# Kernel optimization log

Hardware: AMD Instinct MI355X
Metric: run time of the kernel (lower is better)

The kernel has to match this reference:

```python
import jax, jax.numpy as jnp
from jax import lax

D_MODEL = 1024
BATCH = 32
SEQ = 2048
DEPTH = 2
DEC_BATCH = 8
DEC_SEQ = 32
PAST_LEN = 2048

CHUNK = 64
N_MIXERS = 2
N_LAYERS_A = (DEPTH + 1) // 2
N_LAYERS_B = DEPTH // 2
EPS = 1e-6
NEG_INF = -1e30

A_HEADS = 16
A_HEAD_DIM = D_MODEL // A_HEADS
A_BAND_CHUNKS = 8
A_WINDOW = A_BAND_CHUNKS * CHUNK
REL_CLIP = 128

B_HEADS = 16
B_NOPE = 64
B_ROPE = 32
B_VDIM = 64
KV_LORA = 256
Q_LORA = 384
B_IN = Q_LORA + KV_LORA + B_ROPE + B_HEADS * B_VDIM
ROPE_THETA = 10000.0
Q_BLOCK = 128


def rms_norm(x, g):
    xf = x.astype(jnp.float32)
    y = xf * lax.rsqrt(jnp.mean(xf * xf, axis=-1, keepdims=True) + EPS)
    return (y * g.astype(jnp.float32)).astype(x.dtype)


def ada_norm(x, c, g, w_ada, b_ada):
    mod = jax.nn.silu(c) @ w_ada + b_ada
    shift, scale, gate = jnp.split(mod[:, None, :], 3, axis=-1)
    return rms_norm(x, g) * (1 + scale) + shift, gate


def rotary(x, pos):
    half = x.shape[-1] // 2
    inv = ROPE_THETA ** (-jnp.arange(half, dtype=jnp.float32) / half)
    ang = pos.astype(jnp.float32)[:, None] * inv[None, :]
    cos = jnp.cos(ang)[:, None, :]
    sin = jnp.sin(ang)[:, None, :]
    xf = x.astype(jnp.float32)
    x1, x2 = xf[..., :half], xf[..., half:]
    return jnp.concatenate([x1 * cos - x2 * sin, x2 * cos + x1 * sin], -1).astype(x.dtype)


def chunk_mask(qpos, kpos, n_prev):
    qc = (qpos // CHUNK)[:, None]
    kc = (kpos // CHUNK)[None, :]
    m = (kc <= qc) & (kpos[None, :] >= 0)
    if n_prev is not None:
        m = m & (kc >= qc - n_prev)
    return m


def rel_bias(table, qpos, kpos):
    rel = jnp.clip(qpos[:, None] - kpos[None, :], -REL_CLIP, REL_CLIP) + REL_CLIP
    return table[:, rel].astype(jnp.float32)


def attend(q, k, v, bias, mask, scale):
    s = jnp.einsum('bqhd,bkhd->bhqk', q, k).astype(jnp.float32) * scale
    if bias is not None:
        s = s + bias[None]
    s = jnp.where(mask[None, None], s, NEG_INF)
    p = jax.nn.softmax(s, axis=-1).astype(v.dtype)
    return jnp.einsum('bhqk,bkhd->bqhd', p, v)


def a_project(h, w_in, g_q, g_k):
    B, L, _ = h.shape
    q, k, v, z = jnp.split(h @ w_in, 4, axis=-1)
    q = rms_norm(q.reshape(B, L, A_HEADS, A_HEAD_DIM), g_q)
    k = rms_norm(k.reshape(B, L, A_HEADS, A_HEAD_DIM), g_k)
    v = v.reshape(B, L, A_HEADS, A_HEAD_DIM)
    return q, k, v, z


def a_prompt(h, w_in, g_q, g_k, table, w_out):
    B, S, _ = h.shape
    q, k, v, z = a_project(h, w_in, g_q, g_k)
    n_chunks = S // CHUNK
    pad = A_WINDOW
    band = A_WINDOW + CHUNK
    kp = jnp.pad(k, ((0, 0), (pad, 0), (0, 0), (0, 0)))
    vp = jnp.pad(v, ((0, 0), (pad, 0), (0, 0), (0, 0)))
    qc = q.reshape(B, n_chunks, CHUNK, A_HEADS, A_HEAD_DIM).transpose(1, 0, 2, 3, 4)
    q_off = jnp.arange(CHUNK, dtype=jnp.int32)
    k_off = jnp.arange(band, dtype=jnp.int32)
    scale = A_HEAD_DIM ** -0.5

    def one_chunk(args):
        ci, qi = args
        start = ci * CHUNK
        kb = lax.dynamic_slice_in_dim(kp, start, band, axis=1)
        vb = lax.dynamic_slice_in_dim(vp, start, band, axis=1)
        qpos = start + q_off
        kpos = start - pad + k_off
        return attend(qi, kb, vb, rel_bias(table, qpos, kpos),
                      chunk_mask(qpos, kpos, A_BAND_CHUNKS), scale)

    o = lax.map(one_chunk, (jnp.arange(n_chunks, dtype=jnp.int32), qc))
    o = o.transpose(1, 0, 2, 3, 4).reshape(B, S, A_HEADS * A_HEAD_DIM)
    y = (o * jax.nn.silu(z)) @ w_out
    rows = min(A_WINDOW, S)
    return y, k[:, S - rows:], v[:, S - rows:]


def a_sample(h, cache_k, cache_v, w_in, g_q, g_k, table, w_out):
    B, T, _ = h.shape
    q, k, v, z = a_project(h, w_in, g_q, g_k)
    n_cache = cache_k.shape[1]
    kk = jnp.concatenate([cache_k, k], axis=1)
    vv = jnp.concatenate([cache_v, v], axis=1)
    qpos = PAST_LEN + jnp.arange(T, dtype=jnp.int32)
    kpos = jnp.concatenate([PAST_LEN - n_cache + jnp.arange(n_cache, dtype=jnp.int32), qpos])
    o = attend(q, kk, vv, rel_bias(table, qpos, kpos),
               chunk_mask(qpos, kpos, A_BAND_CHUNKS), A_HEAD_DIM ** -0.5)
    y = (o.reshape(B, T, A_HEADS * A_HEAD_DIM) * jax.nn.silu(z)) @ w_out
    return y, k, v


def mla_inputs(h, pos, w_in, g_cq, w_uq, g_ckv, g_qn, g_qr, g_kr):
    B, L, _ = h.shape
    c_q, c_kv, k_r, z = jnp.split(h @ w_in, [Q_LORA, Q_LORA + KV_LORA, Q_LORA + KV_LORA + B_ROPE], axis=-1)
    q = (rms_norm(c_q, g_cq) @ w_uq).reshape(B, L, B_HEADS, B_NOPE + B_ROPE)
    q = jnp.concatenate([rms_norm(q[..., :B_NOPE], g_qn),
                         rotary(rms_norm(q[..., B_NOPE:], g_qr), pos)], axis=-1)
    c_kv = rms_norm(c_kv, g_ckv)
    k_r = rotary(rms_norm(k_r, g_kr)[:, :, None, :], pos)[:, :, 0, :]
    return q, c_kv, k_r, z


def mla_keys(c_kv, k_r, w_ukv, g_kn):
    B, L, _ = c_kv.shape
    kv = (c_kv @ w_ukv).reshape(B, L, B_HEADS, B_NOPE + B_VDIM)
    k = jnp.concatenate([rms_norm(kv[..., :B_NOPE], g_kn),
                         jnp.broadcast_to(k_r[:, :, None, :], (B, L, B_HEADS, B_ROPE))], axis=-1)
    return k, kv[..., B_NOPE:]


def b_prompt(h, w_in, g_cq, w_uq, g_ckv, w_ukv, g_qn, g_qr, g_kn, g_kr, w_out):
    B, S, _ = h.shape
    pos = jnp.arange(S, dtype=jnp.int32)
    q, c_kv, k_r, z = mla_inputs(h, pos, w_in, g_cq, w_uq, g_ckv, g_qn, g_qr, g_kr)
    k, v = mla_keys(c_kv, k_r, w_ukv, g_kn)
    n_blocks = S // Q_BLOCK
    qb = q.reshape(B, n_blocks, Q_BLOCK, B_HEADS, B_NOPE + B_ROPE).transpose(1, 0, 2, 3, 4)
    q_off = jnp.arange(Q_BLOCK, dtype=jnp.int32)
    scale = (B_NOPE + B_ROPE) ** -0.5

    def one_block(args):
        bi, qi = args
        qpos = bi * Q_BLOCK + q_off
        return attend(qi, k, v, None, chunk_mask(qpos, pos, None), scale)

    o = lax.map(one_block, (jnp.arange(n_blocks, dtype=jnp.int32), qb))
    o = o.transpose(1, 0, 2, 3, 4).reshape(B, S, B_HEADS * B_VDIM)
    y = (o * jax.nn.silu(z)) @ w_out
    return y, c_kv, k_r


def b_sample(h, cache_ckv, cache_kr, w_in, g_cq, w_uq, g_ckv, w_ukv, g_qn, g_qr, g_kn, g_kr, w_out):
    B, T, _ = h.shape
    qpos = PAST_LEN + jnp.arange(T, dtype=jnp.int32)
    q, c_kv, k_r, z = mla_inputs(h, qpos, w_in, g_cq, w_uq, g_ckv, g_qn, g_qr, g_kr)
    k, v = mla_keys(jnp.concatenate([cache_ckv, c_kv], axis=1),
                    jnp.concatenate([cache_kr, k_r], axis=1), w_ukv, g_kn)
    kpos = jnp.arange(PAST_LEN + T, dtype=jnp.int32)
    o = attend(q, k, v, None, chunk_mask(qpos, kpos, None), (B_NOPE + B_ROPE) ** -0.5)
    y = (o.reshape(B, T, B_HEADS * B_VDIM) * jax.nn.silu(z)) @ w_out
    return y, c_kv, k_r


def setup_inputs(seed: int = 0) -> dict:
    key = jax.random.key(seed)
    ks = jax.random.split(key, 32)
    f32 = jnp.float32

    def nrm(k, shape, s):
        return jax.random.normal(k, shape, f32) * s

    def gain(k, shape):
        return 1.0 + 0.02 * jax.random.normal(k, shape, f32)

    a_cache = min(A_WINDOW, PAST_LEN)
    D = D_MODEL
    return {
        "x_prompt": nrm(ks[0], (BATCH, SEQ, D), 1.0),
        "x_sample": nrm(ks[1], (DEC_BATCH, DEC_SEQ, D), 1.0),
        "cache_a_k": nrm(ks[2], (N_LAYERS_A, DEC_BATCH, a_cache, A_HEADS, A_HEAD_DIM), 1.0),
        "cache_a_v": nrm(ks[3], (N_LAYERS_A, DEC_BATCH, a_cache, A_HEADS, A_HEAD_DIM), 1.0),
        "cache_mla_ckv": nrm(ks[4], (N_LAYERS_B, DEC_BATCH, PAST_LEN, KV_LORA), 1.0),
        "cache_mla_krope": nrm(ks[5], (N_LAYERS_B, DEC_BATCH, PAST_LEN, B_ROPE), 1.0),
        "c_prompt": nrm(ks[6], (BATCH, D), 1.0),
        "c_sample": nrm(ks[7], (DEC_BATCH, D), 1.0),
        "norm_g": gain(ks[8], (DEPTH, D)),
        "ada_w": nrm(ks[9], (DEPTH, D, 3 * D), 0.5 * D ** -0.5),
        "ada_b": nrm(ks[10], (DEPTH, 3 * D), 0.02),
        "a_w_in": nrm(ks[11], (N_LAYERS_A, D, 4 * D), D ** -0.5),
        "a_g_q": gain(ks[12], (N_LAYERS_A, A_HEAD_DIM)),
        "a_g_k": gain(ks[13], (N_LAYERS_A, A_HEAD_DIM)),
        "a_rel_bias": nrm(ks[14], (N_LAYERS_A, A_HEADS, 2 * REL_CLIP + 1), 0.5),
        "a_w_out": nrm(ks[15], (N_LAYERS_A, D, D), D ** -0.5),
        "b_w_in": nrm(ks[16], (N_LAYERS_B, D, B_IN), D ** -0.5),
        "b_g_cq": gain(ks[17], (N_LAYERS_B, Q_LORA)),
        "b_w_uq": nrm(ks[18], (N_LAYERS_B, Q_LORA, B_HEADS * (B_NOPE + B_ROPE)), Q_LORA ** -0.5),
        "b_g_ckv": gain(ks[19], (N_LAYERS_B, KV_LORA)),
        "b_w_ukv": nrm(ks[20], (N_LAYERS_B, KV_LORA, B_HEADS * (B_NOPE + B_VDIM)), KV_LORA ** -0.5),
        "b_g_qn": gain(ks[21], (N_LAYERS_B, B_NOPE)),
        "b_g_qr": gain(ks[22], (N_LAYERS_B, B_ROPE)),
        "b_g_kn": gain(ks[23], (N_LAYERS_B, B_NOPE)),
        "b_g_kr": gain(ks[24], (N_LAYERS_B, B_ROPE)),
        "b_w_out": nrm(ks[25], (N_LAYERS_B, B_HEADS * B_VDIM, D), (B_HEADS * B_VDIM) ** -0.5),
    }


def reference(x_prompt, x_sample, cache_a_k, cache_a_v, cache_mla_ckv, cache_mla_krope,
              c_prompt, c_sample, norm_g, ada_w, ada_b,
# ... rest of the reference not shown
```

## Files before the change

kernel.hip:

```cpp
#include <hip/hip_runtime.h>
#include <hip/hip_cooperative_groups.h>
#include <cstdio>
#include <cstdint>
namespace cg = cooperative_groups;
#ifndef MULTI_LAUNCH
#define MULTI_LAUNCH 0
#endif
constexpr int DMODEL = 1024, NBP = 32, SEQ = 2048, NBS = 8, TS = 32;
constexpr int MP = NBP * SEQ;
constexpr int M1 = MP + NBS * TS;
constexpr int SA_STRIDE = 576;
constexpr int RA = MP + NBS * SA_STRIDE;
constexpr int SB_STRIDE = 2112;
constexpr int R2 = MP + NBS * SB_STRIDE;
constexpr float EPSN = 1e-6f;
constexpr float LOG2E = 1.4426950408889634f;
constexpr float QSCALE_A = 0.125f * LOG2E;
constexpr float QSCALE_B = 0.10206207261596575f * LOG2E;
namespace pg8 {
#define PG8_LAS __attribute__((address_space(3)))
typedef unsigned short bf16_t;
typedef short bf16x8 __attribute__((ext_vector_type(8)));
typedef float f32x4 __attribute__((ext_vector_type(4)));
typedef unsigned u32x4 __attribute__((ext_vector_type(4)));
// ... 175 lines not shown
#pragma unroll
                    for (int bj = 0; bj < 2; ++bj)
#pragma unroll
                        for (int n = 0; n < 2; ++n) v[bj][n] = v[bj][n] * g[bj][n] * r;
                } else if (sec == 3) {
#pragma unroll
                    for (int bj = 0; bj < 2; ++bj)
#pragma unroll
                        for (int n = 0; n < 2; ++n) v[bj][n] = silu4(v[bj][n]);
                }
                if (sec == 0 || sec == 3) {
                    bf16_t* d = (sec == 0 ? Q : Z) + (size_t)row * 1024 + cb;
#pragma unroll
                    for (int bj = 0; bj < 2; ++bj)
#pragma unroll
                        for (int n = 0; n < 2; ++n) *(u32x2*)(d + 32 * bj + 16 * n) = pk4(v[bj][n]);
                } else {
                    size_t drow; float* of = nullptr;
                    if (row < MP) { drow = (size_t)row; const int pos = row & (SEQ - 1); if (pos >= SEQ - 512) of = (sec == 1 ? okp : ovp) + ((size_t)((row >> 11) * 512 + pos - (SEQ - 512))) * 1024; }
                    else { const int rs = row - MP; drow = (size_t)MP + (size_t)(rs >> 5) * SA_STRIDE + 512 + (rs & 31); of = (sec == 1 ? oks : ovs) + (size_t)rs * 1024; }
                    bf16_t* d = (sec == 1 ? K : V) + drow * 1024 + cb;
#pragma unroll
                    for (int bj = 0; bj < 2; ++bj)
#pragma unroll
                        for (int n = 0; n < 2; ++n) { *(u32x2*)(d + 32 * bj + 16 * n) = pk4(v[bj][n]); if (of) *(f32x4*)(of + cb + 32 * bj + 16 * n) = v[bj][n]; }
                }
                asm volatile("" ::: "memory");
            }
    }
};
struct EpiRes {
    static constexpr bool PERM = false, AFTER_DRAIN = false;
    const float *xp, *xs; float *yp, *ys; const float* gate;
    __device__ __forceinline__ void operator()(const f32x4 (&acc)[2][2][4][2], const Unit& u, int wr, int wc, int fr, int fq) const {
        const int cb = u.pn * 256 + wc * 64 + 4 * fq;
#pragma unroll
        for (int ai = 0; ai < 2; ++ai)
#pragma unroll
            for (int m = 0; m < 4; ++m) {
                const int row = u.pm * BM + ai * HALF + wr * 64 + m * 16 + fr;
                const float* xi; float* yo; int bb;
                if (row < MP) { xi = xp + (size_t)row * 1024; yo = yp + (size_t)row * 1024; bb = row >> 11; }
                else { const int rs = row - MP; xi = xs + (size_t)rs * 1024; yo = ys + (size_t)rs * 1024; bb = NBP + (rs >> 5); }
                const float* gp = gate + (size_t)bb * 3072;
#pragma unroll
                for (int bj = 0; bj < 2; ++bj)
#pragma unroll
                    for (int n = 0; n < 2; ++n) { const int c = cb + 32 * bj + 16 * n; const f32x4 o = *(const f32x4*)(xi + c) + *(const f32x4*)(gp + c) * acc[ai][bj][m][n]; *(f32x4*)(yo + c) = o; }
                asm volatile("" ::: "memory");
            }
    }
};
struct EpiBin {
    static constexpr bool PERM = false, AFTER_DRAIN = false;
    bf16_t* Z; float* RAW;
    __device__ __forceinline__ void operator()(const f32x4 (&acc)[2][2][4][2], const Unit& u, int wr, int wc, int fr, int fq) const {
        const int cb = u.pn * 256 + wc * 64 + 4 * fq;
#pragma unroll
        for (int ai = 0; ai < 2; ++ai)
#pragma unroll
            for (int m = 0; m < 4; ++m) {
                const int row = u.pm * BM + ai * HALF + wr * 64 + m * 16 + fr;
#pragma unroll
                for (int bj = 0; bj < 2; ++bj)
#pragma unroll
                    for (int n = 0; n < 2; ++n) { const int c = cb + 32 * bj + 16 * n;
                        if (u.pn < 4) *(u32x2*)(Z + (size_t)row * 1024 + c) = pk4(silu4(acc[ai][bj][m][n]));
                        else *(f32x4*)(RAW + (size_t)row * 768 + (c - 1024)) = acc[ai][bj][m][n]; }
            }
    }
};
struct EpiUq {
    static constexpr bool PERM = false, AFTER_DRAIN = false;
    bf16_t* Q; const float *gqn, *gqr, *CS;
    __device__ __forceinline__ void operator()(const f32x4 (&acc)[2][2][4][2], const Unit& u, int wr, int wc, int fr, int fq) const {
        if (u.pn < 4) {
            const int head = u.pn * 4 + wc;
#pragma unroll
            for (int ai = 0; ai < 2; ++ai)
#pragma unroll
                for (int m = 0; m < 4; ++m) {
                    const int row = u.pm * BM + ai * HALF + wr * 64 + m * 16 + fr;
                    float s = (ssq4(acc[ai][0][m][0]) + ssq4(acc[ai][0][m][1])) + (ssq4(acc[ai][1][m][0]) + ssq4(acc[ai][1][m][1]));
                    s = red_fq(s);
                    const float r = rsqrtf(s * (1.f / 64.f) + EPSN) * QSCALE_B;
                    bf16_t* d = Q + (size_t)row * 1536 + head * 96 + 4 * fq;
#pragma unroll
                    for (int bj = 0; bj < 2; ++bj)
#pragma unroll
                        for (int n = 0; n < 2; ++n) *(u32x2*)(d + 32 * bj + 16 * n) = pk4(acc[ai][bj][m][n] * *(const f32x4*)(gqn + 32 * bj + 16 * n + 4 * fq) * r);
                    asm volatile("" ::: "memory");
                }
        } else {
#pragma unroll
            for (int ai = 0; ai < 2; ++ai)
#pragma unroll
                for (int m = 0; m < 4; ++m) {
                    const int row = u.pm * BM + ai * HALF + wr * 64 + m * 16 + fr;
                    const int pos = row < MP ? (row & (SEQ - 1)) : SEQ + ((row - MP) & 31);
#pragma unroll
                    for (int bj = 0; bj < 2; ++bj) {
// ... 149 lines not shown
#undef AT_QK
#undef AT_SMPV
#undef AT_TAKE
    if (active) {
        const float inv = 1.f / o2[0];
        const size_t ob = (size_t)qrow * 1024 + u.head * 64 + 4 * hi;
#pragma unroll
        for (int dblk = 0; dblk < 2; ++dblk)
#pragma unroll
            for (int g = 0; g < 4; ++g) {
                const u32x2 zz = *(const u32x2*)(Z + ob + 32 * dblk + 8 * g);
                const float z0 = __uint_as_float(zz.x << 16), z1 = __uint_as_float(zz.x & 0xffff0000u), z2 = __uint_as_float(zz.y << 16), z3 = __uint_as_float(zz.y & 0xffff0000u);
                const f32x16& o = dblk == 0 ? o0 : o1;
                u32x2 w; w.x = pg8::pkbf(o[4 * g + 0] * inv * z0, o[4 * g + 1] * inv * z1); w.y = pg8::pkbf(o[4 * g + 2] * inv * z2, o[4 * g + 3] * inv * z3);
                *(u32x2*)(U + ob + 32 * dblk + 8 * g) = w;
            }
    }
#undef AT_GLOAD
#undef AT_SWRITE
}
__device__ __forceinline__ bool prompt_unit(int k, int G, int bid, int& bh, int& qb) {
    if (G == 256) { if (k >= 16) return false; const int x = bid & 7, j = bid >> 3; bh = (4 * k + (j >> 3)) * 8 + x; qb = ((j & 7) + k) & 7; return true; }
    const int u = bid + k * G; if (u >= 4096) return false; bh = u >> 3; qb = u & 7; return true;
}
}
#define LAS __attribute__((address_space(3)))
typedef unsigned short bf16;
typedef unsigned v4u __attribute__((ext_vector_type(4)));
typedef unsigned v2u __attribute__((ext_vector_type(2)));
typedef float f32x4 __attribute__((ext_vector_type(4)));
constexpr size_t MiB = 1u << 20;
constexpr size_t WS_MOD = 0;
constexpr size_t MOD_BYTES = 2 * 40 * 3072 * 4;
constexpr size_t WS_CS = 1 * MiB;
constexpr size_t WS_W_AIN = 4 * MiB, WS_W_AOUT = 12 * MiB, WS_W_BIN = 14 * MiB, WS_W_UQ = 18 * MiB, WS_W_UKV = 20 * MiB, WS_W_BOUT = 22 * MiB;
constexpr size_t WS_H = 24 * MiB;
constexpr size_t WS_CKV = 153 * MiB;
constexpr size_t WS_KR = 194 * MiB;
constexpr size_t WS_X = 200 * MiB;
constexpr size_t WS_QA = WS_X, WS_KA = WS_X + 129 * MiB, WS_VA = WS_X + 267 * MiB, WS_ZA = WS_X + 405 * MiB;
constexpr size_t WS_ZB = WS_X, WS_RAW = WS_X + 129 * MiB, WS_QB = WS_RAW, WS_CQ = WS_X + 322 * MiB, WS_KN = WS_X + 371 * MiB, WS_VB = WS_X + 532 * MiB;
constexpr size_t WS_END = WS_X + 694 * MiB;
static_assert((size_t)M1 * 1024 * 2 <= 129 * MiB && (size_t)RA * 1024 * 2 <= 138 * MiB && (size_t)M1 * 768 * 4 <= 193 * MiB && (size_t)M1 * 384 * 2 <= 49 * MiB && (size_t)R2 * 1024 * 2 <= 161 * MiB, "ws map");
static_assert((size_t)R2 * 256 * 2 <= 41 * MiB && (size_t)R2 * 32 * 2 <= 6 * MiB && WS_ZA + 129 * MiB <= WS_END && WS_VB + 161 * MiB <= WS_END && WS_END <= 1024 * MiB, "ws map");
constexpr size_t O_YP = 0, O_YS = 67108864, O_AKP = 67371008, O_AVP = 84148224, O_AKS = 100925440, O_AVS = 101187584, O_CKVP = 101449728, O_KRP = 118226944, O_CKVS = 120324096, O_KRS = 120389632;
constexpr int LDS_TOTAL = 147456;
static_assert(at::LDS_BYTES <= LDS_TOTAL && pg8::STAGE_BYTES <= LDS_TOTAL, "LDS");

__device__ __forceinline__ float wave_sum(float v) {
#pragma unroll
    for (int o = 1; o < 64; o <<= 1) v += __shfl_xor(v, o);
    return v;
}
__device__ __forceinline__ unsigned pk2(float lo, float hi) { return pg8::pkbf(lo, hi); }
__device__ __forceinline__ int src_col(int gemm, int g) {
    const int lc = ((g >> 3) * 8 + (g & 3) * 2 + ((g >> 2) & 1)) * 32;
    switch (gemm) {
    case 2: if (lc < 1024) return 672 + lc; if (lc < 1408) return lc - 1024; if (lc < 1664) return 384 + (lc - 1408); if (lc < 1696) return 640 + (lc - 1664); return -1;
    case 3: if (lc < 1024) return (lc >> 6) * 96 + (lc & 63); return ((lc - 1024) >> 5) * 96 + 64;
    case 4: if (lc < 1024) return (lc >> 6) * 128 + (lc & 63); return ((lc - 1024) >> 6) * 128 + 64 + (lc & 63);
    default: return lc;
    }
}
__device__ __forceinline__ void transpose_item(const float* W, int K, int Nsrc, int sc, bf16* WT, int g, int k0, LAS float* scr, int lane) {
#pragma unroll 8
    for (int i = 0; i < 32; ++i) { const int kk = 2 * i + (lane >> 5); scr[kk * 33 + (lane & 31)] = sc >= 0 ? W[(size_t)(k0 + kk) * Nsrc + sc + (lane & 31)] : 0.f; }
    asm volatile("s_waitcnt lgkmcnt(0)" ::: "memory");
    const int c = lane & 7;
#pragma unroll
    for (int j = 0; j < 4; ++j) { const int n = (lane >> 3) + 8 * j; const LAS float* s = scr + (8 * c) * 33 + n;
        v4u o; o.x = pk2(s[0 * 33], s[1 * 33]); o.y = pk2(s[2 * 33], s[3 * 33]); o.z = pk2(s[4 * 33], s[5 * 33]); o.w = pk2(s[6 * 33], s[7 * 33]);
        *(v4u*)(WT + (size_t)(32 * g + n) * K + k0 + 8 * c) = o; }
    asm volatile("s_waitcnt lgkmcnt(0)" ::: "memory");
}
__device__ __forceinline__ void cvt8(const float* s, bf16* d) { const f32x4 a = *(const f32x4*)s, b = *(const f32x4*)(s + 4); v4u o; o.x = pk2(a[0], a[1]); o.y = pk2(a[2], a[3]); o.z = pk2(b[0], b[1]); o.w = pk2(b[2], b[3]); *(v4u*)d = o; }

struct Args { const float* in[26]; float* out; unsigned char* ws; int ph_lo, ph_hi; };

__device__ __forceinline__ void adanorm_rows(const float* xp, const float* xs, const float* g, const float* mod, bf16* H, int gw, int NGW, int lane) {
    for (int row = gw; row < M1; row += NGW) {
        const float* xr; int bb;
        if (row < MP) { xr = xp + (size_t)row * 1024; bb = row >> 11; } else { xr = xs + (size_t)(row - MP) * 1024; bb = NBP + ((row - MP) >> 5); }
        const float* md = mod + (size_t)bb * 3072;
        f32x4 v[4]; float s = 0.f;
#pragma unroll
        for (int j = 0; j < 4; ++j) { v[j] = *(const f32x4*)(xr + 4 * lane + 256 * j); s += pg8::ssq4(v[j]); }
        const float r = rsqrtf(wave_sum(s) * (1.f / 1024.f) + EPSN);
#pragma unroll
        for (int j = 0; j < 4; ++j) { const int c = 4 * lane + 256 * j;
            const f32x4 gg = *(const f32x4*)(g + c), sh = *(const f32x4*)(md + c), sc = *(const f32x4*)(md + 1024 + c);
            const f32x4 h = v[j] * r * gg * (sc + 1.f) + sh;
            v2u o; o.x = pk2(h[0], h[1]); o.y = pk2(h[2], h[3]); *(v2u*)(H + (size_t)row * 1024 + c) = o; }
    }
}

__global__ void __launch_bounds__(512, 2) hybrid_fwd(Args args) {
    extern __shared__ __attribute__((aligned(16))) unsigned char lds_raw[];
    LAS unsigned char* lds = (LAS unsigned char*)lds_raw;
    const int tid = threadIdx.x, lane = tid & 63, wave = __builtin_amdgcn_readfirstlane(tid >> 6);
    const int G = gridDim.x, bid = blockIdx.x;
    const int gw = bid * 8 + wave, NGW = G * 8;
    const int gt = bid * 512 + tid, NGT = G * 512;
    const int lo = args.ph_lo, hi = args.ph_hi;
#ifndef PHMASK
#define PHMASK 0x7ff
#endif
#ifndef PROBE_REP
#define PROBE_REP 0
#endif
#define REP(k) for (int rep_ = 0; rep_ < 1 + ((PROBE_REP >> (k)) & 1); ++rep_)
#define IN(k) (((PHMASK >> (k)) & 1) && lo <= (k) && (k) < hi)
typedef const __attribute__((address_space(4))) Args* KArgs;
#define PHASE_ARGS() KArgs A = (KArgs)__builtin_amdgcn_kernarg_segment_ptr(); asm volatile("" : "+s"(A)); unsigned char* ws = A->ws; float* out = A->out; (void)ws; (void)out
#define WSP(T, off) ((T*)(ws + (off)))
#define SEAM(k) do { if (IN(k) && IN((k) + 1)) { cg::this_grid().sync(); } } while (0)

    if (IN(0)) REP(0) {
        PHASE_ARGS();
        float* mod = WSP(float, WS_MOD); float* CS = WSP(float, WS_CS);
        bf16 *W_AIN = WSP(bf16, WS_W_AIN), *W_AOUT = WSP(bf16, WS_W_AOUT), *W_BIN = WSP(bf16, WS_W_BIN), *W_UQ = WSP(bf16, WS_W_UQ), *W_UKV = WSP(bf16, WS_W_UKV), *W_BOUT = WSP(bf16, WS_W_BOUT);
        bf16 *KA = WSP(bf16, WS_KA), *VA = WSP(bf16, WS_VA), *CKV = WSP(bf16, WS_CKV), *KR = WSP(bf16, WS_KR);
        {
            LAS float* scr = (LAS float*)(lds + wave * 10240);
            constexpr int I0 = 16 * 128, I1 = 16 * 32, I2 = 16 * 56, I3 = 6 * 48, I4 = 4 * 64, I5 = 16 * 32;
            for (int it = gw; it < I0 + I1 + I2 + I3 + I4 + I5; it += NGW) {
                int r = it;
                if (r < I0) { const int g = r % 128; transpose_item(A->in[11], 1024, 4096, src_col(0, g), W_AIN, g, (r / 128) * 64, scr, lane); continue; } r -= I0;
                if (r < I1) { const int g = r % 32; transpose_item(A->in[15], 1024, 1024, src_col(1, g), W_AOUT, g, (r / 32) * 64, scr, lane); continue; } r -= I1;
                if (r < I2) { const int g = r % 56; transpose_item(A->in[16], 1024, 1696, src_col(2, g), W_BIN, g, (r / 56) * 64, scr, lane); continue; } r -= I2;
                if (r < I3) { const int g = r % 48; transpose_item(A->in[18], 384, 1536, src_col(3, g), W_UQ, g, (r / 48) * 64, scr, lane); continue; } r -= I3;
                if (r < I4) { const int g = r % 64; transpose_item(A->in[20], 256, 2048, src_col(4, g), W_UKV, g, (r / 64) * 64, scr, lane); continue; } r -= I4;
                { const int g = r % 32; transpose_item(A->in[25], 1024, 1024, src_col(5, g), W_BOUT, g, (r / 32) * 64, scr, lane); }
            }
        }
        for (int it = bid; it < 2 * 48; it += G) {
            const int l = it / 48, jb = it % 48;
            LAS float* sl = (LAS float*)(lds + wave * 10240);
            float acc[40];
#pragma unroll
            for (int b = 0; b < 40; ++b) acc[b] = 0.f;
            for (int pass = 0; pass < 2; ++pass) {
                const int k0 = (wave + 8 * pass) * 64;
                for (int e = lane; e < 40 * 64; e += 64) { const int bb = e >> 6, k = e & 63; const float c = bb < NBP ? A->in[6][(size_t)bb * 1024 + k0 + k] : A->in[7][(size_t)(bb - NBP) * 1024 + k0 + k]; sl[e] = c / (1.f + __expf(-c)); }
                asm volatile("s_waitcnt lgkmcnt(0)" ::: "memory");
                const float* W = A->in[9] + (size_t)l * 1024 * 3072 + (size_t)k0 * 3072 + jb * 64 + lane;
                for (int k = 0; k < 64; k += 4) {
                    const float w0 = W[(size_t)k * 3072], w1 = W[(size_t)(k + 1) * 3072], w2 = W[(size_t)(k + 2) * 3072], w3 = W[(size_t)(k + 3) * 3072];
#pragma unroll
                    for (int b = 0; b < 40; ++b) { const f32x4 sv = *(const LAS f32x4*)(sl + b * 64 + k); acc[b] += (sv[0] * w0 + sv[1] * w1) + (sv[2] * w2 + sv[3] * w3); }
                }
                asm volatile("s_waitcnt lgkmcnt(0)" ::: "memory");
            }
            __syncthreads();
            LAS float* red = (LAS float*)lds;
#pragma unroll
            for (int b = 0; b < 40; ++b) red[(wave * 40 + b) * 64 + lane] = acc[b];
            __syncthreads();
            for (int e = tid; e < 40 * 64; e += 512) { const int b = e >> 6, j = e & 63; float sum = A->in[10][(size_t)l * 3072 + jb * 64 + j];
#pragma unroll
                for (int w = 0; w < 8; ++w) sum += red[(w * 40 + b) * 64 + j];
                mod[((size_t)l * 40 + b) * 3072 + jb * 64 + j] = sum; }
            __syncthreads();
        }
        for (int i = gt; i < NBS * SA_STRIDE * 128; i += NGT) {
            const int c8 = i & 127, rr = (i >> 7) % SA_STRIDE, bs = (i >> 7) / SA_STRIDE;
            const size_t d = ((size_t)MP + (size_t)bs * SA_STRIDE + rr) * 1024 + c8 * 8;
            if (rr < 512) { const size_t s = ((size_t)bs * 512 + rr) * 1024 + c8 * 8; cvt8(A->in[2] + s, KA + d); cvt8(A->in[3] + s, VA + d); }
            else if (rr >= 544) { *(v4u*)(KA + d) = (v4u){0, 0, 0, 0}; *(v4u*)(VA + d) = (v4u){0, 0, 0, 0}; }
        }
        for (int i = gt; i < NBS * SB_STRIDE * 32; i += NGT) {
            const int c8 = i & 31, rr = (i >> 5) % SB_STRIDE, bs = (i >> 5) / SB_STRIDE;
            const size_t d = ((size_t)MP + (size_t)bs * SB_STRIDE + rr) * 256 + c8 * 8;
            if (rr < 2048) cvt8(A->in[4] + ((size_t)bs * 2048 + rr) * 256 + c8 * 8, CKV + d);
            else if (rr >= 2080) *(v4u*)(CKV + d) = (v4u){0, 0, 0, 0};
        }
        for (int i = gt; i < NBS * SB_STRIDE * 4; i += NGT) {
            const int c8 = i & 3, rr = (i >> 2) % SB_STRIDE, bs = (i >> 2) / SB_STRIDE;
            const size_t d = ((size_t)MP + (size_t)bs * SB_STRIDE + rr) * 32 + c8 * 8;
            if (rr < 2048) cvt8(A->in[5] + ((size_t)bs * 2048 + rr) * 32 + c8 * 8, KR + d);
            else if (rr >= 2080) *(v4u*)(KR + d) = (v4u){0, 0, 0, 0};
        }
        for (int i = gt; i < 2112 * 16; i += NGT) {
            const int pos = i >> 4, k = i & 15;
            const float inv = exp2f(-(float)k * (13.287712379549449f / 16.f));
            const float ang = (float)pos * inv;
            const double tr = (double)ang * 0.15915494309189535;
            const float fr = (float)(tr - floor(tr + 0.5));
            CS[pos * 32 + k] = __builtin_amdgcn_cosf(fr); CS[pos * 32 + 16 + k] = __builtin_amdgcn_sinf(fr);
        }
    }
    SEAM(0);
    if (IN(1)) REP(1) { PHASE_ARGS(); adanorm_rows(A->in[0], A->in[1], A->in[8], WSP(float, WS_MOD), WSP(bf16, WS_H), gw, NGW, lane); }
    SEAM(1);
    if (IN(2)) REP(2) {
        PHASE_ARGS();
        int Kop = 1024; asm volatile("" : "+s"(Kop)); pg8::Gemm g{WSP(bf16, WS_H), WSP(bf16, WS_W_AIN), M1, 4096, Kop}; pg8::StaticOrder S; S.init(M1, 4096, G, bid);
        pg8::EpiAin E{WSP(bf16, WS_QA), WSP(bf16, WS_KA), WSP(bf16, WS_VA), WSP(bf16, WS_ZA), A->in[12], A->in[13], out + O_AKP, out + O_AVP, out + O_AKS, out + O_AVS};
        pg8::gemm_phase<pg8::EpiAin, pg8::StaticOrder, true, true>(lds, g, S, E);
    }
    SEAM(2);
    if (IN(3)) REP(3) {
        PHASE_ARGS();
        bf16 *QA = WSP(bf16, WS_QA), *KA = WSP(bf16, WS_KA), *VA = WSP(bf16, WS_VA), *ZA = WSP(bf16, WS_ZA), *H = WSP(bf16, WS_H); const float* tblp = A->in[14];
        __syncthreads();
        { int bh, qb;
          for (int k = 0; at::prompt_unit(k, G, bid, bh, qb); ++k) {
            at::AttnUnit a; const int b = bh >> 4, c0 = 4 * qb, tf = c0 > 8 ? c0 - 8 : 0;
            a.qrow0 = b * SEQ + 256 * qb; a.nq = 256; a.krow0 = b * SEQ + 64 * tf; a.nt = c0 + 3 - tf + 1; a.lastvalid = 64; a.head = bh & 15; a.c0 = c0; a.tf = tf;
            at::attn_unit<false>(lds, a, QA, KA, nullptr, VA, ZA, H, tblp);
          } }
        for (int s = bid; s < 128; s += G) {
            at::AttnUnit a; const int bs = s >> 4;
            a.qrow0 = MP + bs * TS; a.nq = 32; a.krow0 = MP + bs * SA_STRIDE; a.nt = 9; a.lastvalid = 32; a.head = s & 15; a.c0 = 8; a.tf = 0;
            at::attn_unit<false>(lds, a, QA, KA, nullptr, VA, ZA, H, tblp);
        }
    }
    SEAM(3);
    if (IN(4)) REP(4) {
        PHASE_ARGS();
        int Kop = 1024; asm volatile("" : "+s"(Kop)); pg8::Gemm g{WSP(bf16, WS_H), WSP(bf16, WS_W_AOUT), M1, 1024, Kop}; pg8::StaticOrder S; S.init(M1, 1024, G, bid);
        pg8::EpiRes E{A->in[0], A->in[1], out + O_YP, out + O_YS, WSP(float, WS_MOD) + 2048};
        pg8::gemm_phase<pg8::EpiRes, pg8::StaticOrder, true, true>(lds, g, S, E);
    }
    SEAM(4);
    if (IN(5)) REP(5) { PHASE_ARGS(); adanorm_rows(out + O_YP, out + O_YS, A->in[8] + 1024, WSP(float, WS_MOD) + 40 * 3072, WSP(bf16, WS_H), gw, NGW, lane); }
    SEAM(5);
    if (IN(6)) REP(6) {
        PHASE_ARGS();
        int Kop = 1024; asm volatile("" : "+s"(Kop)); pg8::Gemm g{WSP(bf16, WS_H), WSP(bf16, WS_W_BIN), M1, 1792, Kop}; pg8::StaticOrder S; S.init(M1, 1792, G, bid);
        pg8::EpiBin E{WSP(bf16, WS_ZB), WSP(float, WS_RAW)};
        pg8::gemm_phase<pg8::EpiBin, pg8::StaticOrder, true, true>(lds, g, S, E);
    }
    SEAM(6);
    if (IN(7)) REP(7) {
        PHASE_ARGS();
        const float* RAW = WSP(float, WS_RAW); const float* CS = WSP(float, WS_CS); bf16 *CQ = WSP(bf16, WS_CQ), *CKV = WSP(bf16, WS_CKV), *KR = WSP(bf16, WS_KR);
        const float *gcq = A->in[17], *gckv = A->in[19], *gkr = A->in[24];
        for (int row = gw; row < M1; row += NGW) {
            const float* rw = RAW + (size_t)row * 768;
            int pos; size_t drow, orow;
            if (row < MP) { pos = row & (SEQ - 1); drow = (size_t)row; orow = (size_t)row; }
            else { const int rs = row - MP; pos = SEQ + (rs & 31); drow = (size_t)MP + (size_t)(rs >> 5) * SB_STRIDE + 2048 + (rs & 31); orow = (size_t)rs; }
            float* ockv = (row < MP ? out + O_CKVP : out + O_CKVS) + orow * 256;
            float* okr = (row < MP ? out + O_KRP : out + O_KRS) + orow * 32;
            float q[6]; float s = 0.f;
#pragma unroll
            for (int j = 0; j < 6; ++j) { q[j] = rw[lane + 64 * j]; s += q[j] * q[j]; }
            float r = rsqrtf(wave_sum(s) * (1.f / 384.f) + EPSN);
#pragma unroll
            for (int j = 0; j < 6; ++j) { const float v = q[j] * r * gcq[lane + 64 * j]; const unsigned b = pk2(v, 0.f); CQ[(size_t)row * 384 + lane + 64 * j] = (bf16)(b & 0xffffu); }
            const f32x4 kv = *(const f32x4*)(rw + 384 + 4 * lane);
            r = rsqrtf(wave_sum(pg8::ssq4(kv)) * (1.f / 256.f) + EPSN);
            const f32x4 kvn = kv * r * *(const f32x4*)(gckv + 4 * lane);
            *(f32x4*)(ockv + 4 * lane) = kvn;
            { v2u o; o.x = pk2(kvn[0], kvn[1]); o.y = pk2(kvn[2], kvn[3]); *(v2u*)(CKV + drow * 256 + 4 * lane) = o; }
            const float kr = lane < 32 ? rw[640 + lane] : 0.f;
            r = rsqrtf(wave_sum(kr * kr) * (1.f / 32.f) + EPSN);
            const float kn = kr * r * (lane < 32 ? gkr[lane] : 0.f);
            const float pr = __shfl_xor(kn, 16);
            const float cs = CS[pos * 32 + (lane & 15)], sn = CS[pos * 32 + 16 + (lane & 15)];
            const float ro = (lane & 16) ? (kn * cs + pr * sn) : (kn * cs - pr * sn);
            if (lane < 32) { okr[lane] = ro; const unsigned b = pk2(ro, 0.f); KR[drow * 32 + lane] = (bf16)(b & 0xffffu); }
        }
    }
    SEAM(7);
    if (IN(8)) REP(8) {
        { PHASE_ARGS(); int Kop = 384; asm volatile("" : "+s"(Kop)); pg8::Gemm g{WSP(bf16, WS_CQ), WSP(bf16, WS_W_UQ), M1, 1536, Kop}; pg8::StaticOrder S; S.init(M1, 1536, G, bid);
          pg8::EpiUq E{WSP(bf16, WS_QB), A->in[21], A->in[22], WSP(float, WS_CS)};
          pg8::gemm_phase<pg8::EpiUq, pg8::StaticOrder, true, true>(lds, g, S, E); }
        __syncthreads();
        { PHASE_ARGS(); int Kop = 256; asm volatile("" : "+s"(Kop)); pg8::Gemm g{WSP(bf16, WS_CKV), WSP(bf16, WS_W_UKV), R2, 2048, Kop}; pg8::StaticOrder S; S.init(R2, 2048, G, bid);
          pg8::EpiUkv E{WSP(bf16, WS_KN), WSP(bf16, WS_VB), A->in[23]};
          pg8::gemm_phase<pg8::EpiUkv, pg8::StaticOrder, true, true>(lds, g, S, E); }
    }
    SEAM(8);
    if (IN(9)) REP(9) {
        PHASE_ARGS();
        bf16 *QB = WSP(bf16, WS_QB), *KN = WSP(bf16, WS_KN), *KR = WSP(bf16, WS_KR), *VB = WSP(bf16, WS_VB), *ZB = WSP(bf16, WS_ZB), *H = WSP(bf16, WS_H);
        __syncthreads();
        { int bh, qb;
          for (int k = 0; at::prompt_unit(k, G, bid, bh, qb); ++k) {
            at::AttnUnit a; const int b = bh >> 4;
            a.qrow0 = b * SEQ + 256 * qb; a.nq = 256; a.krow0 = b * SEQ; a.nt = 4 * qb + 4; a.lastvalid = 64; a.head = bh & 15; a.c0 = 4 * qb; a.tf = 0;
            at::attn_unit<true>(lds, a, QB, KN, KR, VB, ZB, H, nullptr);
          } }
        for (int s = bid; s < 128; s += G) {
            at::AttnUnit a; const int bs = s >> 4;
            a.qrow0 = MP + bs * TS; a.nq = 32; a.krow0 = MP + bs * SB_STRIDE; a.nt = 33; a.lastvalid = 32; a.head = s & 15; a.c0 = 32; a.tf = 0;
            at::attn_unit<true>(lds, a, QB, KN, KR, VB, ZB, H, nullptr);
        }
    }
    SEAM(9);
    if (IN(10)) REP(10) {
        PHASE_ARGS();
        int Kop = 1024; asm volatile("" : "+s"(Kop)); pg8::Gemm g{WSP(bf16, WS_H), WSP(bf16, WS_W_BOUT), M1, 1024, Kop}; pg8::StaticOrder S; S.init(M1, 1024, G, bid);
        pg8::EpiRes E{out + O_YP, out + O_YS, out + O_YP, out + O_YS, WSP(float, WS_MOD) + 40 * 3072 + 2048};
        pg8::gemm_phase<pg8::EpiRes, pg8::StaticOrder, true, true>(lds, g, S, E);
    }
#undef IN
#undef SEAM
}

constexpr int N_PHASES = 11;
extern "C" void kernel_launch(void* const* d_in, const int* in_sizes, int n_in, void* d_out, int out_size, void* d_ws, size_t ws_size, hipStream_t stream) {
    static int grid = 0;
    if (grid == 0) {
        if (n_in != 26 || ws_size < WS_END) { fprintf(stderr, "kernel_launch: unexpected inputs (n_in %d, ws %zu, need %zu)\n", n_in, ws_size, (size_t)WS_END); grid = -1; return; }
        int dev = 0, cus = 0, per_cu = 0;
        hipGetDevice(&dev); hipDeviceGetAttribute(&cus, hipDeviceAttributeMultiprocessorCount, dev);
        hipFuncSetAttribute((const void*)hybrid_fwd, hipFuncAttributeMaxDynamicSharedMemorySize, LDS_TOTAL);
        hipOccupancyMaxActiveBlocksPerMultiprocessor(&per_cu, (const void*)hybrid_fwd, 512, LDS_TOTAL);
        if (per_cu < 1) { fprintf(stderr, "kernel_launch: occupancy query says %d blocks per CU\n", per_cu); per_cu = 1; }
        (void)hipGetLastError();
        grid = cus * per_cu;
    }
    if (grid < 0) return;
    Args a{};
    for (int i = 0; i < 26; ++i) a.in[i] = (const float*)d_in[i];
    a.out = (float*)d_out; a.ws = (unsigned char*)d_ws;
#if MULTI_LAUNCH
    for (int p = 0; p < N_PHASES; ++p) { a.ph_lo = p; a.ph_hi = p + 1; hipLaunchKernelGGL(hybrid_fwd, dim3(grid), dim3(512), LDS_TOTAL, stream, a); }
#else
    a.ph_lo = 0; a.ph_hi = N_PHASES;
    void* kargs[] = {&a};
    hipError_t e = hipLaunchCooperativeKernel((const void*)hybrid_fwd, dim3(grid), dim3(512), kargs, LDS_TOTAL, stream);
    if (e != hipSuccess) fprintf(stderr, "cooperative launch failed: %s (grid %d)\n", hipGetErrorString(e), grid);
#endif
}
```

Measured before the change: 3.314 ms.

## Fuse layer-1 AdaNorm into residual epilogue, add XCD-hierarchical grid barrier

```diff
diff --git a/kernel.hip b/kernel.hip
--- a/kernel.hip
+++ b/kernel.hip
@@ -231,6 +231,7 @@
 struct EpiRes {
     static constexpr bool PERM = false, AFTER_DRAIN = false;
     const float *xp, *xs; float *yp, *ys; const float* gate;
+    bf16_t* YG; const float* G1; float* ssq;
     __device__ __forceinline__ void operator()(const f32x4 (&acc)[2][2][4][2], const Unit& u, int wr, int wc, int fr, int fq) const {
         const int cb = u.pn * 256 + wc * 64 + 4 * fq;
 #pragma unroll
@@ -242,17 +243,20 @@
                 if (row < MP) { xi = xp + (size_t)row * 1024; yo = yp + (size_t)row * 1024; bb = row >> 11; }
                 else { const int rs = row - MP; xi = xs + (size_t)rs * 1024; yo = ys + (size_t)rs * 1024; bb = NBP + (rs >> 5); }
                 const float* gp = gate + (size_t)bb * 3072;
+                float sq = 0.f;
 #pragma unroll
                 for (int bj = 0; bj < 2; ++bj)
 #pragma unroll
-                    for (int n = 0; n < 2; ++n) { const int c = cb + 32 * bj + 16 * n; const f32x4 o = *(const f32x4*)(xi + c) + *(const f32x4*)(gp + c) * acc[ai][bj][m][n]; *(f32x4*)(yo + c) = o; }
+                    for (int n = 0; n < 2; ++n) { const int c = cb + 32 * bj + 16 * n; const f32x4 o = *(const f32x4*)(xi + c) + *(const f32x4*)(gp + c) * acc[ai][bj][m][n]; *(f32x4*)(yo + c) = o;
+                        if (YG) { sq += ssq4(o); *(u32x2*)(YG + (size_t)row * 1024 + c) = pk4(o * *(const f32x4*)(G1 + (size_t)bb * 1024 + c)); } }
+                if (YG) { sq = red_fq(sq); if (fq == 0) atomicAdd(ssq + row, sq); }
                 asm volatile("" ::: "memory");
             }
     }
 };
 struct EpiBin {
     static constexpr bool PERM = false, AFTER_DRAIN = false;
-    bf16_t* Z; float* RAW;
+    bf16_t* Z; float* RAW; const float* ssq; const float* SW;
     __device__ __forceinline__ void operator()(const f32x4 (&acc)[2][2][4][2], const Unit& u, int wr, int wc, int fr, int fq) const {
         const int cb = u.pn * 256 + wc * 64 + 4 * fq;
 #pragma unroll
@@ -260,12 +264,17 @@
 #pragma unroll
             for (int m = 0; m < 4; ++m) {
                 const int row = u.pm * BM + ai * HALF + wr * 64 + m * 16 + fr;
+                const int bb = row < MP ? (row >> 11) : NBP + ((row - MP) >> 5);
+                const float r = rsqrtf(ssq[row] * (1.f / 1024.f) + EPSN);
+                const float* sw = SW + (size_t)bb * 1792;
 #pragma unroll
                 for (int bj = 0; bj < 2; ++bj)
 #pragma unroll
                     for (int n = 0; n < 2; ++n) { const int c = cb + 32 * bj + 16 * n;
-                        if (u.pn < 4) *(u32x2*)(Z + (size_t)row * 1024 + c) = pk4(silu4(acc[ai][bj][m][n]));
-                        else *(f32x4*)(RAW + (size_t)row * 768 + (c - 1024)) = acc[ai][bj][m][n]; }
+                        const f32x4 v = acc[ai][bj][m][n] * r + *(const f32x4*)(sw + c);
+                        if (u.pn < 4) *(u32x2*)(Z + (size_t)row * 1024 + c) = pk4(silu4(v));
+                        else *(f32x4*)(RAW + (size_t)row * 768 + (c - 1024)) = v; }
+                asm volatile("" ::: "memory");
             }
     }
 };
@@ -481,19 +490,24 @@
 constexpr size_t MiB = 1u << 20;
 constexpr size_t WS_MOD = 0;
 constexpr size_t MOD_BYTES = 2 * 40 * 3072 * 4;
+constexpr size_t WS_BAR = 1 * MiB - 16384;
 constexpr size_t WS_CS = 1 * MiB;
+constexpr size_t WS_G1 = 2 * MiB;
+constexpr size_t WS_SW = 2 * MiB + 256 * 1024;
+constexpr size_t WS_SSQ = 3 * MiB;
 constexpr size_t WS_W_AIN = 4 * MiB, WS_W_AOUT = 12 * MiB, WS_W_BIN = 14 * MiB, WS_W_UQ = 18 * MiB, WS_W_UKV = 20 * MiB, WS_W_BOUT = 22 * MiB;
 constexpr size_t WS_H = 24 * MiB;
 constexpr size_t WS_CKV = 153 * MiB;
 constexpr size_t WS_KR = 194 * MiB;
 constexpr size_t WS_X = 200 * MiB;
 constexpr size_t WS_QA = WS_X, WS_KA = WS_X + 129 * MiB, WS_VA = WS_X + 267 * MiB, WS_ZA = WS_X + 405 * MiB;
+constexpr size_t WS_YG = WS_ZA;
 constexpr size_t WS_ZB = WS_X, WS_RAW = WS_X + 129 * MiB, WS_QB = WS_RAW, WS_CQ = WS_X + 322 * MiB, WS_KN = WS_X + 371 * MiB, WS_VB = WS_X + 532 * MiB;
 constexpr size_t WS_END = WS_X + 694 * MiB;
 static_assert((size_t)M1 * 1024 * 2 <= 129 * MiB && (size_t)RA * 1024 * 2 <= 138 * MiB && (size_t)M1 * 768 * 4 <= 193 * MiB && (size_t)M1 * 384 * 2 <= 49 * MiB && (size_t)R2 * 1024 * 2 <= 161 * MiB, "ws map");
 static_assert((size_t)R2 * 256 * 2 <= 41 * MiB && (size_t)R2 * 32 * 2 <= 6 * MiB && WS_ZA + 129 * MiB <= WS_END && WS_VB + 161 * MiB <= WS_END && WS_END <= 1024 * MiB, "ws map");
 constexpr size_t O_YP = 0, O_YS = 67108864, O_AKP = 67371008, O_AVP = 84148224, O_AKS = 100925440, O_AVS = 101187584, O_CKVP = 101449728, O_KRP = 118226944, O_CKVS = 120324096, O_KRS = 120389632;
-constexpr int LDS_TOTAL = 147456;
+constexpr int LDS_TOTAL = 147456, LDS_MISC = 131072 + 320;
 static_assert(at::LDS_BYTES <= LDS_TOTAL && pg8::STAGE_BYTES <= LDS_TOTAL, "LDS");
 
 __device__ __forceinline__ float wave_sum(float v) {
@@ -524,22 +538,105 @@
 }
 __device__ __forceinline__ void cvt8(const float* s, bf16* d) { const f32x4 a = *(const f32x4*)s, b = *(const f32x4*)(s + 4); v4u o; o.x = pk2(a[0], a[1]); o.y = pk2(a[2], a[3]); o.z = pk2(b[0], b[1]); o.w = pk2(b[2], b[3]); *(v4u*)d = o; }
 
+#define GAS __attribute__((address_space(1)))
+#define RLX_AGENT __ATOMIC_RELAXED, __HIP_MEMORY_SCOPE_AGENT
+#define XB_TMO      128
+#define XB_XCNT(j)  (256  + 64 * (j))
+#define XB_XSUB(j)  (1280 + 64 * (j))
+#define XB_XGEN(j)  (2304 + 64 * (j))
+#define XB_TOP      3328
+#define XB_TOPGEN   3392
+#define XCD_BAR_WORDS 3456
+#define XB_SPIN_CAP (1u << 18)
+
+__device__ __forceinline__ unsigned xb_ld(unsigned* p)              { return __hip_atomic_load(p, __ATOMIC_RELAXED, __HIP_MEMORY_SCOPE_AGENT); }
+__device__ __forceinline__ unsigned xb_add(unsigned* p, unsigned v) { return __hip_atomic_fetch_add(p, v, __ATOMIC_RELAXED, __HIP_MEMORY_SCOPE_AGENT); }
+__device__ __forceinline__ unsigned xb_xcc_id() { return (unsigned)__builtin_amdgcn_s_getreg((3 << 11) | 20) & 0xFu; }
+#define XB_SPIN(cond, bar) do { unsigned _sp = 0; while (cond) { __builtin_amdgcn_s_sleep(1); \
+    if ((++_sp & 255u) == 0u) { if (xb_ld(&(bar)[XB_TMO])) break; if (_sp > XB_SPIN_CAP) { atomicAdd(&(bar)[XB_TMO], 1u); break; } } } } while (0)
+
+struct XcdBarrier {
+    unsigned* bar; unsigned x;
+    volatile LAS unsigned* st;
+};
+
+__device__ __forceinline__ XcdBarrier xcd_barrier_post(unsigned* bar, volatile LAS unsigned* st) {
+    XcdBarrier b; b.bar = bar; b.x = xb_xcc_id(); b.st = st;
+    if (threadIdx.x == 0) (void)xb_add(&bar[XB_XCNT(b.x)], 1u);
+    return b;
+}
+__device__ __forceinline__ void xcd_barrier_complete(unsigned* bar, unsigned x, unsigned& nloc, unsigned& nx) {
+    const unsigned G = gridDim.x * gridDim.y * gridDim.z;
+    unsigned sum, cnt, mine, sp = 0u;
+    for (;;) {
+        sum = 0u; cnt = 0u; mine = 0u;
+#pragma unroll
+        for (unsigned j = 0; j < 16; ++j) { const unsigned c = xb_ld(&bar[XB_XCNT(j)]); sum += c; cnt += (c > 0u) ? 1u : 0u; mine = (j == x) ? c : mine; }
+        if (sum == G) break;
+        __builtin_amdgcn_s_sleep(1);
+        if ((++sp & 255u) == 0u) { if (xb_ld(&bar[XB_TMO])) break; if (sp > XB_SPIN_CAP) { atomicAdd(&bar[XB_TMO], 1u); break; } }
+    }
+    nloc = mine > 0u ? mine : 1u; nx = cnt > 0u ? cnt : 1u;
+}
+
+__device__ __forceinline__ void xcd_barrier(const XcdBarrier& b) {
+    asm volatile("s_waitcnt vmcnt(0)" ::: "memory");
+    __syncthreads();
+    if (threadIdx.x == 0) {
+        unsigned* bar = b.bar;
+        __builtin_amdgcn_s_waitcnt(0);
+        unsigned nloc = b.st[0], nx = b.st[1];
+        if (nloc == 0u) { xcd_barrier_complete(bar, b.x, nloc, nx); b.st[0] = nloc; b.st[1] = nx; }
+        const unsigned old = xb_add(&bar[XB_XSUB(b.x)], 1u);
+        const unsigned gen = old / nloc;
+        if (old + 1u == (gen + 1u) * nloc) {
+            __builtin_amdgcn_fence(__ATOMIC_RELEASE, "agent");
+            asm volatile("s_waitcnt vmcnt(0)" ::: "memory");
+            const unsigned og = xb_add(&bar[XB_TOP], 1u);
+            const unsigned tg = og / nx;
+            if (og + 1u == (tg + 1u) * nx) xb_add(&bar[XB_TOPGEN], 1u);
+            else XB_SPIN(xb_ld(&bar[XB_TOPGEN]) == tg, bar);
+            __builtin_amdgcn_fence(__ATOMIC_ACQUIRE, "agent");
+            xb_add(&bar[XB_XGEN(b.x)], 1u);
+            asm volatile("s_waitcnt vmcnt(0)" ::: "memory");
+        } else {
+            XB_SPIN(xb_ld(&bar[XB_XGEN(b.x)]) == gen, bar);
+            __builtin_amdgcn_fence(__ATOMIC_ACQUIRE, "agent");
+            asm volatile("s_waitcnt vmcnt(0)" ::: "memory");
+        }
+    }
+    __syncthreads();
+}
+
 struct Args { const float* in[26]; float* out; unsigned char* ws; int ph_lo, ph_hi; };
 
 __device__ __forceinline__ void adanorm_rows(const float* xp, const float* xs, const float* g, const float* mod, bf16* H, int gw, int NGW, int lane) {
-    for (int row = gw; row < M1; row += NGW) {
+    for (int grp = gw; grp < M1 / 4; grp += NGW) {
+        const int row0 = grp * 4;
         const float* xr; int bb;
-        if (row < MP) { xr = xp + (size_t)row * 1024; bb = row >> 11; } else { xr = xs + (size_t)(row - MP) * 1024; bb = NBP + ((row - MP) >> 5); }
+        if (row0 < MP) { xr = xp + (size_t)row0 * 1024; bb = row0 >> 11; } else { xr = xs + (size_t)(row0 - MP) * 1024; bb = NBP + ((row0 - MP) >> 5); }
         const float* md = mod + (size_t)bb * 3072;
-        f32x4 v[4]; float s = 0.f;
-#pragma unroll
-        for (int j = 0; j < 4; ++j) { v[j] = *(const f32x4*)(xr + 4 * lane + 256 * j); s += pg8::ssq4(v[j]); }
-        const float r = rsqrtf(wave_sum(s) * (1.f / 1024.f) + EPSN);
+        f32x4 v[4][4]; float s[4];
+#pragma unroll
+        for (int q = 0; q < 4; ++q) { s[q] = 0.f;
+#pragma unroll
+            for (int j = 0; j < 4; ++j) v[q][j] = *(const f32x4*)(xr + (size_t)q * 1024 + 4 * lane + 256 * j); }
+#pragma unroll
+        for (int q = 0; q < 4; ++q)
+#pragma unroll
+            for (int j = 0; j < 4; ++j) s[q] += pg8::ssq4(v[q][j]);
+#pragma unroll
+        for (int o = 1; o < 64; o <<= 1) {
+#pragma unroll
+            for (int q = 0; q < 4; ++q) s[q] += __shfl_xor(s[q], o); }
+#pragma unroll
+        for (int q = 0; q < 4; ++q) s[q] = rsqrtf(s[q] * (1.f / 1024.f) + EPSN);
 #pragma unroll
         for (int j = 0; j < 4; ++j) { const int c = 4 * lane + 256 * j;
-            const f32x4 gg = *(const f32x4*)(g + c), sh = *(const f32x4*)(md + c), sc = *(const f32x4*)(md + 1024 + c);
-            const f32x4 h = v[j] * r * gg * (sc + 1.f) + sh;
-            v2u o; o.x = pk2(h[0], h[1]); o.y = pk2(h[2], h[3]); *(v2u*)(H + (size_t)row * 1024 + c) = o; }
+            const f32x4 gg = *(const f32x4*)(g + c) * (*(const f32x4*)(md + 1024 + c) + 1.f), sh = *(const f32x4*)(md + c);
+#pragma unroll
+            for (int q = 0; q < 4; ++q) { const f32x4 h = v[q][j] * s[q] * gg + sh;
+                v2u o; o.x = pk2(h[0], h[1]); o.y = pk2(h[2], h[3]); *(v2u*)(H + (size_t)(row0 + q) * 1024 + c) = o; } }
     }
 }
 
@@ -551,8 +648,16 @@
     const int gw = bid * 8 + wave, NGW = G * 8;
     const int gt = bid * 512 + tid, NGT = G * 512;
     const int lo = args.ph_lo, hi = args.ph_hi;
+    volatile LAS unsigned* MISC = (volatile LAS unsigned*)(lds + LDS_MISC);
+    if (tid < 16) MISC[tid] = 0u;
+    __syncthreads();
+    XcdBarrier bar; bar.bar = nullptr; bar.x = 0; bar.st = nullptr;
+    if (hi - lo > 1) bar = xcd_barrier_post((unsigned*)(args.ws + WS_BAR), MISC + 8);
 #ifndef PHMASK
 #define PHMASK 0x7ff
+#endif
+#ifndef PROBE_SYNC
+#define PROBE_SYNC 0
 #endif
 #ifndef PROBE_REP
 #define PROBE_REP 0
@@ -562,7 +667,7 @@
 typedef const __attribute__((address_space(4))) Args* KArgs;
 #define PHASE_ARGS() KArgs A = (KArgs)__builtin_amdgcn_kernarg_segment_ptr(); asm volatile("" : "+s"(A)); unsigned char* ws = A->ws; float* out = A->out; (void)ws; (void)out
 #define WSP(T, off) ((T*)(ws + (off)))
-#define SEAM(k) do { if (IN(k) && IN((k) + 1)) { cg::this_grid().sync(); } } while (0)
+#define SEAM(k) do { if (IN(k) && IN((k) + 1)) { if ((k) == 0) cg::this_grid().sync(); else xcd_barrier(bar); } } while (0)
 
     if (IN(0)) REP(0) {
         PHASE_ARGS();
@@ -629,6 +734,7 @@
             if (rr < 2048) cvt8(A->in[5] + ((size_t)bs * 2048 + rr) * 32 + c8 * 8, KR + d);
             else if (rr >= 2080) *(v4u*)(KR + d) = (v4u){0, 0, 0, 0};
         }
+        { float* SSQ = WSP(float, WS_SSQ); for (int i = gt; i < M1; i += NGT) SSQ[i] = 0.f; }
         for (int i = gt; i < 2112 * 16; i += NGT) {
             const int pos = i >> 4, k = i & 15;
             const float inv = exp2f(-(float)k * (13.287712379549449f / 16.f));
@@ -639,7 +745,25 @@
         }
     }
     SEAM(0);
-    if (IN(1)) REP(1) { PHASE_ARGS(); adanorm_rows(A->in[0], A->in[1], A->in[8], WSP(float, WS_MOD), WSP(bf16, WS_H), gw, NGW, lane); }
+    if (IN(1)) REP(1) { PHASE_ARGS();
+        const float* mod1 = WSP(float, WS_MOD) + 40 * 3072;
+        {
+            float* G1 = WSP(float, WS_G1); const float* g1 = A->in[8] + 1024;
+            for (int i = gt; i < 40 * 1024; i += NGT) { const int bb = i >> 10, c = i & 1023; G1[i] = g1[c] * (1.f + mod1[(size_t)bb * 3072 + 1024 + c]); }
+            float* SW = WSP(float, WS_SW); const bf16* WB = WSP(bf16, WS_W_BIN);
+            for (int lc = gw; lc < 1792; lc += NGW) {
+                const int lg = lc >> 5, pn = lg >> 3, rem = lg & 7, crow_ = (pn * 8 + (rem & 1) * 4 + (rem >> 1)) * 32 + (lc & 31);
+                const v4u w0 = *(const v4u*)(WB + (size_t)crow_ * 1024 + 16 * lane), w1 = *(const v4u*)(WB + (size_t)crow_ * 1024 + 16 * lane + 8);
+                float wf[16];
+#pragma unroll
+                for (int e = 0; e < 4; ++e) { wf[2 * e] = __uint_as_float(w0[e] << 16); wf[2 * e + 1] = __uint_as_float(w0[e] & 0xffff0000u); wf[8 + 2 * e] = __uint_as_float(w1[e] << 16); wf[8 + 2 * e + 1] = __uint_as_float(w1[e] & 0xffff0000u); }
+                for (int bb = 0; bb < 40; ++bb) { const float* sh = mod1 + (size_t)bb * 3072 + 16 * lane; float a = 0.f;
+#pragma unroll
+                    for (int e = 0; e < 4; ++e) { const f32x4 x = *(const f32x4*)(sh + 4 * e); a += (x[0] * wf[4 * e] + x[1] * wf[4 * e + 1]) + (x[2] * wf[4 * e + 2] + x[3] * wf[4 * e + 3]); }
+                    a = wave_sum(a); if (lane == 0) SW[(size_t)bb * 1792 + lc] = a; }
+            }
+        }
+        adanorm_rows(A->in[0], A->in[1], A->in[8], WSP(float, WS_MOD), WSP(bf16, WS_H), gw, NGW, lane); }
     SEAM(1);
     if (IN(2)) REP(2) {
         PHASE_ARGS();
@@ -668,16 +792,14 @@
     if (IN(4)) REP(4) {
         PHASE_ARGS();
         int Kop = 1024; asm volatile("" : "+s"(Kop)); pg8::Gemm g{WSP(bf16, WS_H), WSP(bf16, WS_W_AOUT), M1, 1024, Kop}; pg8::StaticOrder S; S.init(M1, 1024, G, bid);
-        pg8::EpiRes E{A->in[0], A->in[1], out + O_YP, out + O_YS, WSP(float, WS_MOD) + 2048};
+        pg8::EpiRes E{A->in[0], A->in[1], out + O_YP, out + O_YS, WSP(float, WS_MOD) + 2048, WSP(bf16, WS_YG), WSP(float, WS_G1), WSP(float, WS_SSQ)};
         pg8::gemm_phase<pg8::EpiRes, pg8::StaticOrder, true, true>(lds, g, S, E);
     }
-    SEAM(4);
-    if (IN(5)) REP(5) { PHASE_ARGS(); adanorm_rows(out + O_YP, out + O_YS, A->in[8] + 1024, WSP(float, WS_MOD) + 40 * 3072, WSP(bf16, WS_H), gw, NGW, lane); }
-    SEAM(5);
+    if (IN(4) && IN(6)) { xcd_barrier(bar); }
     if (IN(6)) REP(6) {
         PHASE_ARGS();
-        int Kop = 1024; asm volatile("" : "+s"(Kop)); pg8::Gemm g{WSP(bf16, WS_H), WSP(bf16, WS_W_BIN), M1, 1792, Kop}; pg8::StaticOrder S; S.init(M1, 1792, G, bid);
-        pg8::EpiBin E{WSP(bf16, WS_ZB), WSP(float, WS_RAW)};
+        int Kop = 1024; asm volatile("" : "+s"(Kop)); pg8::Gemm g{WSP(bf16, WS_YG), WSP(bf16, WS_W_BIN), M1, 1792, Kop}; pg8::StaticOrder S; S.init(M1, 1792, G, bid);
+        pg8::EpiBin E{WSP(bf16, WS_ZB), WSP(float, WS_RAW), WSP(float, WS_SSQ), WSP(float, WS_SW)};
         pg8::gemm_phase<pg8::EpiBin, pg8::StaticOrder, true, true>(lds, g, S, E);
     }
     SEAM(6);
@@ -743,9 +865,12 @@
     if (IN(10)) REP(10) {
         PHASE_ARGS();
         int Kop = 1024; asm volatile("" : "+s"(Kop)); pg8::Gemm g{WSP(bf16, WS_H), WSP(bf16, WS_W_BOUT), M1, 1024, Kop}; pg8::StaticOrder S; S.init(M1, 1024, G, bid);
-        pg8::EpiRes E{out + O_YP, out + O_YS, out + O_YP, out + O_YS, WSP(float, WS_MOD) + 40 * 3072 + 2048};
+        pg8::EpiRes E{out + O_YP, out + O_YS, out + O_YP, out + O_YS, WSP(float, WS_MOD) + 40 * 3072 + 2048, nullptr, nullptr, nullptr};
         pg8::gemm_phase<pg8::EpiRes, pg8::StaticOrder, true, true>(lds, g, S, E);
     }
+#if PROBE_SYNC
+    if (hi - lo > 1) { for (int q = 0; q < 18; ++q) cg::this_grid().sync(); }
+#endif
 #undef IN
 #undef SEAM
 }
@@ -764,6 +889,7 @@
         grid = cus * per_cu;
     }
     if (grid < 0) return;
+    hipMemsetAsync((char*)d_ws + WS_BAR, 0, 16384, stream);
     Args a{};
     for (int i = 0; i < 26; ++i) a.in[i] = (const float*)d_in[i];
     a.out = (float*)d_out; a.ws = (unsigned char*)d_ws;
```

After: 3.163 ms. 1.05x faster.
